# Kernel optimization log

Measured on AMD Instinct MI355X. Metric: run time of the kernel, lower is better.

The kernel has to match this reference:

```python
"""Hybrid diffusion / flow-matching backbone over latent tokens.

DEPTH layers, each: adaLN-modulated RMSNorm -> ONE combined input projection whose
columns are split among three parallel head groups (differential attention with 2-D
axial rotary | bidirectional HGRN2 gated linear recurrence | FNet 2-D Fourier mixing)
-> concatenation over head groups -> ONE output projection -> gated residual; then
adaLN-modulated RMSNorm -> gated ConvFFN -> gated residual. Context tokens form an
un-noised prefix processed by the same weights (modulated by c_ctx) and read only
context; latent tokens read context + latent.

Inputs:  x (BATCH, SEQ, D_MODEL), c (BATCH, D_MODEL), ctx (BATCH, CTX_LEN, D_MODEL),
         c_ctx (D_MODEL,), per-layer weights stacked over a leading DEPTH axis.
Output:  latent stream (BATCH, SEQ, D_MODEL) after the final RMSNorm.
"""
import math
import jax, jax.numpy as jnp
from jax import lax
import numpy as np

D_MODEL = 1024
BATCH = 8
SEQ = 2048
DEPTH = 2

GRID_W = 64
CTX_LEN = 256
N_HEADS_A = 4
DH_A = 64
DV_A = 2 * DH_A
WIDTH_A = N_HEADS_A * DV_A
N_HEADS_B = 4
DK_B = 64
DV_B = 64
WIDTH_BK = N_HEADS_B * DK_B
WIDTH_B = N_HEADS_B * DV_B
FN_GROUPS = 4
FN_GROUP_DIM = 64
WIDTH_C = FN_GROUPS * FN_GROUP_DIM
MIX_WIDTH = WIDTH_A + WIDTH_B + WIDTH_C
PROJ_SIZES = (WIDTH_A, WIDTH_A, WIDTH_A, WIDTH_BK, WIDTH_BK, WIDTH_BK, WIDTH_B, WIDTH_B, WIDTH_C)
PROJ_WIDTH = 3 * WIDTH_A + 3 * WIDTH_BK + 2 * WIDTH_B + WIDTH_C
D_FF = 2816
CONV_W = 3
Q_BLOCK = 128
CHUNK = 64
ROPE_BASE = 10000.0
EPS = 1e-6


def rms_norm(x, w):
    xf = x.astype(jnp.float32)
    y = xf * lax.rsqrt(jnp.mean(xf * xf, axis=-1, keepdims=True) + EPS)
    return (y * w.astype(jnp.float32)).astype(x.dtype)


def modulate(h, shift, scale):
    return h * (1 + scale) + shift


def flip(a):
    return jnp.flip(a, axis=1)


def axial_rope(rows):
    pos_r = jnp.repeat(jnp.arange(rows), GRID_W).astype(jnp.float32)
    pos_c = jnp.tile(jnp.arange(GRID_W), rows).astype(jnp.float32)
    half = DH_A // 2
    inv_freq = ROPE_BASE ** (-jnp.arange(0, half, 2, dtype=jnp.float32) / half)
    ang_r = pos_r[:, None] * inv_freq
    ang_c = pos_c[:, None] * inv_freq
    ang = jnp.concatenate([ang_r, ang_r, ang_c, ang_c], axis=-1)
    return jnp.cos(ang), jnp.sin(ang)


def _rotate_half(p):
    h = p.shape[-1] // 2
    return jnp.concatenate([-p[..., h:], p[..., :h]], axis=-1)


def apply_axial_rope(t, cos, sin):
    t_row, t_col = jnp.split(t, 2, axis=-1)
    rot = jnp.concatenate([_rotate_half(t_row), _rotate_half(t_col)], axis=-1)
    cos = cos[None, :, None, None, :]
    sin = sin[None, :, None, None, :]
    return (t * cos + rot * sin).astype(t.dtype)


def diff_attend(q, k, v, lam):
    s = jnp.einsum('bqhcd,bkhcd->bhcqk', q, k).astype(jnp.float32) * (DH_A ** -0.5)
    p = jax.nn.softmax(s, axis=-1)
    a = p[:, :, 0] - lam * p[:, :, 1]
    return jnp.einsum('bhqk,bkhd->bqhd', a, v.astype(jnp.float32))


def diff_attend_blocks(q, k, v, lam):
    b, l = q.shape[:2]
    nb = l // Q_BLOCK
    qb = q.reshape(b, nb, Q_BLOCK, N_HEADS_A, 2, DH_A).transpose(1, 0, 2, 3, 4, 5)
    o = lax.map(lambda blk: diff_attend(blk, k, v, lam), qb)
    return o.transpose(1, 0, 2, 3, 4).reshape(b, l, N_HEADS_A, DV_A)


def diff_head_norm(o, w, lam_init):
    b, l = o.shape[:2]
    return (rms_norm(o, w) * (1.0 - lam_init)).reshape(b, l, WIDTH_A)


def log_forget(z, lb):
    zf = z.astype(jnp.float32)
    return jnp.logaddexp(jnp.log(lb), jnp.log1p(-lb) + jax.nn.log_sigmoid(zf))


def hgrn_scan(q, k, v, logf, s0):
    b, l, h, _ = q.shape
    dv = v.shape[-1]
    nc = l // CHUNK

    def chunks(a):
        return a.reshape(b, nc, CHUNK, h, a.shape[-1]).transpose(1, 0, 3, 2, 4)

    lower = jnp.tril(jnp.ones((CHUNK, CHUNK), dtype=bool))[:, :, None]

    def step(state, blk):
        qc, kc, vc, gc = blk
        cum = jnp.cumsum(gc, axis=2)
        rel = jnp.where(lower, cum[:, :, :, None, :] - cum[:, :, None, :, :], -jnp.inf)
        scores = jnp.einsum('bhtd,bhsd,bhtsd->bhts', qc, kc, jnp.exp(rel))
        o = (jnp.einsum('bhts,bhsv->bhtv', scores, vc)
             + jnp.einsum('bhtd,bhdv->bhtv', qc * jnp.exp(cum), state))
        cum_end = cum[:, :, -1:, :]
        state = (jnp.exp(cum_end)[:, :, 0, :, None] * state
                 + jnp.einsum('bhsd,bhsv->bhdv', kc * jnp.exp(cum_end - cum), vc))
        return state, o

    state, o = lax.scan(step, s0, (chunks(q), chunks(k), chunks(v), chunks(logf)))
    return o.transpose(1, 0, 3, 2, 4).reshape(b, l, h, dv), state


def hgrn_final_state(k, v, logf):
    tail = flip(jnp.cumsum(flip(logf), axis=1)) - logf
    return jnp.einsum('blhk,blhv->bhkv', k * jnp.exp(tail), v)


def hgrn_bidir(m, s_fwd, s_bwd):
    o_f, st_f = hgrn_scan(m['qh'], m['kf'], m['vh'], m['gf'], s_fwd)
    o_b, st_b = hgrn_scan(flip(m['qh']), flip(m['kb']), flip(m['vh']), flip(m['gb']), s_bwd)
    return o_f + flip(o_b), st_f, st_b


def hgrn_out(o, og, w):
    b, l = o.shape[:2]
    return (rms_norm(o, w) * jax.nn.silu(og.astype(jnp.float32))).reshape(b, l, WIDTH_B)


def fourier_mix(u, w):
    b, l, _ = u.shape
    ug = u.astype(jnp.float32).reshape(b, l, FN_GROUPS, FN_GROUP_DIM)
    y = jnp.fft.fft2(ug, axes=(1, 3), norm='ortho').real.reshape(b, l, WIDTH_C)
    return y.astype(u.dtype) @ w


def conv_ffn(h, w_up, conv_w, conv_b, w_down):
    u = h @ w_up
    up = jnp.pad(u, ((0, 0), (1, 1), (0, 0)))
    u = up[:, :-2] * conv_w[0] + up[:, 1:-1] * conv_w[1] + up[:, 2:] * conv_w[2] + conv_b
    gate, val = jnp.split(u, 2, axis=-1)
    return (jax.nn.silu(gate) * val) @ w_down


def unpack(p, lb):
    b, l, _ = p.shape
    idx = np.cumsum(PROJ_SIZES)[:-1].tolist()
    qa, ka, va, qh, zf, zb, ih, gh, uf = jnp.split(p, idx, axis=-1)
    gf = log_forget(zf, lb[0]).reshape(b, l, N_HEADS_B, DK_B)
    gb = log_forget(zb, lb[1]).reshape(b, l, N_HEADS_B, DK_B)
    return {
        'qa': qa.reshape(b, l, N_HEADS_A, 2, DH_A),
        'ka': ka.reshape(b, l, N_HEADS_A, 2, DH_A),
        'va': va.reshape(b, l, N_HEADS_A, DV_A),
        'qh': qh.reshape(b, l, N_HEADS_B, DK_B).astype(jnp.float32),
        'gf': gf, 'gb': gb,
        'kf': -jnp.expm1(gf), 'kb': -jnp.expm1(gb),
        'vh': ih.reshape(b, l, N_HEADS_B, DV_B).astype(jnp.float32),
        'og': gh.reshape(b, l, N_HEADS_B, DV_B),
        'uf': uf,
    }


def merge(att, rec, four, w_out, dt):
    return jnp.concatenate([att.astype(dt), rec.astype(dt), four.astype(dt)], axis=-1) @ w_out


def setup_inputs(seed: int = 0) -> dict:
    key = jax.random.key(seed)
    ks = jax.random.split(key, 20)
    f32 = jnp.float32

    def nrm(k, shape, s):
        return s * jax.random.normal(k, shape, f32)

    return {
        'x': nrm(ks[0], (BATCH, SEQ, D_MODEL), 1.0),
        'c': nrm(ks[1], (BATCH, D_MODEL), 1.0),
        'ctx': nrm(ks[2], (BATCH, CTX_LEN, D_MODEL), 1.0),
        'c_ctx': nrm(ks[3], (D_MODEL,), 1.0),
        'w_ada': nrm(ks[4], (DEPTH, D_MODEL, 6 * D_MODEL), 0.5 * D_MODEL ** -0.5),
        'b_ada': nrm(ks[5], (DEPTH, 6 * D_MODEL), 0.02),
        'norm1_w': 1.0 + nrm(ks[6], (DEPTH, D_MODEL), 0.05),
        'norm2_w': 1.0 + nrm(ks[7], (DEPTH, D_MODEL), 0.05),
        'w_in': nrm(ks[8], (DEPTH, D_MODEL, PROJ_WIDTH), D_MODEL ** -0.5),
        'lam_qk': nrm(ks[9], (DEPTH, 4, DH_A), 0.1),
        'subln_w': 1.0 + nrm(ks[10], (DEPTH, DV_A), 0.05),
        'lb_param': nrm(ks[11], (DEPTH, 2, WIDTH_BK), 0.5),
        'hgrn_norm_w': 1.0 + nrm(ks[12], (DEPTH, DV_B), 0.05),
        'w_fnet': nrm(ks[13], (DEPTH, WIDTH_C, WIDTH_C), WIDTH_C ** -0.5),
        'w_out': nrm(ks[14], (DEPTH, MIX_WIDTH, D_MODEL), MIX_WIDTH ** -0.5),
        'w_up': nrm(ks[15], (DEPTH, D_MODEL, 2 * D_FF), D_MODEL ** -0.5),
        'conv_w': jnp.array([0.0, 1.0, 0.0], f32)[None, :, None] + nrm(ks[16], (DEPTH, CONV_W, 2 * D_FF), 0.2),
        'conv_b': nrm(ks[17], (DEPTH, 2 * D_FF), 0.02),
        'w_down': nrm(ks[18], (DEPTH, D_FF, D_MODEL), D_FF ** -0.5),
        'final_norm_w': 1.0 + nrm(ks[19], (D_MODEL,), 0.05),
    }


def reference(x, c, ctx, c_ctx, w_ada, b_ada, norm1_w, norm2_w, w_in, lam_qk, subln_w,
              lb_param, hgrn_norm_w, w_fnet, w_out, w_up, conv_w, conv_b, w_down, final_norm_w):
    b, l, _ = x.shape
    rows = l // GRID_W
    cos, sin = axial_rope(rows)
    lb_all = jnp.cumsum(jax.nn.softmax(lb_param.astype(jnp.float32), axis=0), axis=0)
    lb_all = lb_all - lb_all[0:1]
    c_act = jax.nn.silu(c)
    cc_act = jax.nn.silu(c_ctx)
    xc = ctx
    for li in range(DEPTH):
        last = li == DEPTH - 1
        dt = x.dtype
        mod = c_act @ w_ada[li] + b_ada[li]
        sh1, sc1, g1, sh2, sc2, g2 = jnp.split(mod[:, None, :], 6, axis=-1)
        mod_c = cc_act @ w_ada[li] + b_ada[li]
        sh1c, sc1c, g1c, sh2c, sc2c, g2c = jnp.split(mod_c[None, None, :], 6, axis=-1)
        lam_init = 0.8 - 0.6 * math.exp(-0.3 * li)
        lq1, lk1, lq2, lk2 = lam_qk[li].astype(jnp.float32)
        lam = jnp.exp(jnp.sum(lq1 * lk1)) - jnp.exp(jnp.sum(lq2 * lk2)) + lam_init

        m = unpack(modulate(rms_norm(x, norm1_w[li]), sh1, sc1) @ w_in[li], lb_all[li])
        mc = unpack(modulate(rms_norm(xc, norm1_w[li]), sh1c, sc1c) @ w_in[li], lb_all[li])

        k_all = jnp.concatenate([mc['ka'], apply_axial_rope(m['ka'], cos, sin)], axis=1)
        v_all = jnp.concatenate([mc['va'], m['va']], axis=1)
        att = diff_head_norm(diff_attend_blocks(apply_axial_rope(m['qa'], cos, sin), k_all, v_all, lam),
                             subln_w[li], lam_init)

        if last:
            s_f = hgrn_final_state(mc['kf'], mc['vh'], mc['gf'])
            s_b = hgrn_final_state(flip(mc['kb']), flip(mc['vh']), flip(mc['gb']))
        else:
            zeros = jnp.zeros((xc.shape[0], N_HEADS_B, DK_B, DV_B), jnp.float32)
            o_c, s_f, s_b = hgrn_bidir(mc, zeros, zeros)
        o_l, _, _ = hgrn_bidir(m, s_f, s_b)
        rec = hgrn_out(o_l, m['og'], hgrn_norm_w[li])

        four = fourier_mix(m['uf'], w_fnet[li])

        x = x + g1 * merge(att, rec, four, w_out[li], dt)
        x = x + g2 * conv_ffn(modulate(rms_norm(x, norm2_w[li]), sh2, sc2),
                              w_up[li], conv_w[li], conv_b[li], w_down[li])

        if not last:
            att_c = diff_head_norm(diff_attend(mc['qa'], mc['ka'], mc['va'], lam), subln_w[li], lam_init)
            rec_c = hgrn_out(o_c, mc['og'], hgrn_norm_w[li])
            four_c = fourier_mix(mc['uf'], w_fnet[li])
            xc = xc + g1c * merge(att_c, rec_c, four_c, w_out[li], dt)
            xc = xc + g2c * conv_ffn(modulate(rms_norm(xc, norm2_w[li]), sh2c, sc2c),
                                     w_up[li], conv_w[li], conv_b[li], w_down[li])
    return rms_norm(x, final_norm_w)
```

## Files before the change

kernel.hip:

```cpp
#include <hip/hip_runtime.h>
#include <hip/hip_cooperative_groups.h>
#include <cstdio>
#include <cstdint>
__device__ __forceinline__ int tid_opaque() { int t = threadIdx.x; asm volatile("" : "+v"(t)); return t; }
namespace pg8 {
#define PG8_LAS __attribute__((address_space(3)))
typedef unsigned short bf16_t;
typedef short bf16x8 __attribute__((ext_vector_type(8)));
typedef float f32x4 __attribute__((ext_vector_type(4)));
typedef unsigned u32x4 __attribute__((ext_vector_type(4)));
constexpr int BM = 256, BK = 64, HALF = 128, HTB = HALF * BK * 2  , STAGE_BYTES = 8 * HTB, NXCD = 8, WGM = 8;

__host__ __device__ __forceinline__ int lds_byte(int r, int c) { const int st = (r >> 4) * 2 + (c >> 5), rr = r & 15, cc = c & 31, ob = rr * 64 + cc * 2; return st * 1024 + (ob ^ (((ob >> 9) & 1) << 5)); }
__host__ __device__ __forceinline__ void stage_rc(int b, int& R, int& C) { const int st = b / 1024, sb = b % 1024, swz = sb ^ (((sb >> 9) & 1) << 5); R = (st >> 1) * 16 + swz / 64; C = (st & 1) * 32 + (swz % 64) / 2; }
__host__ __device__ __forceinline__ int perm32(int rho) { const int n = rho >> 4, i = rho & 15; return 8 * (i >> 2) + 4 * n + (i & 3); }

struct Unit { int pm, pn; };
struct Gemm { const bf16_t* A; const bf16_t* Bt; int M, N, K, pad; };

struct StaticOrder {
    int nM, nN, nwg, G, c;
    __host__ __device__ void init(int M, int N, int G_, int c_) { nM = M / BM; nN = N / BM; nwg = nM * nN; G = G_; c = c_; }
    __host__ __device__ bool next(int i, Unit& u) const {
        const long L = (long)i * G + c; if (L >= nwg) return false;
        int wgid = (int)L; { const int q = nwg / NXCD, r = nwg % NXCD, xcd = wgid % NXCD, off = wgid / NXCD; wgid = (xcd < r ? xcd * (q + 1) : r * (q + 1) + (xcd - r) * q) + off; }
        const int nig = WGM * nN, gid = wgid / nig, fm = gid * WGM, gsz = (nM - fm) < WGM ? (nM - fm) : WGM;
        u.pm = fm + ((wgid % nig) % gsz); u.pn = (wgid % nig) / gsz; return true;
    }
    __device__ __forceinline__ void a_ready(const Unit&) const {}
    __device__ __forceinline__ void done(const Unit&) const {}
};

template <class Epi, class Sched, bool ALIGN_EPI = false, bool SP2 = false>
__device__ __forceinline__ void gemm_phase(PG8_LAS unsigned char* lds, const Gemm g, const Sched& S, const Epi& E) {
    const int tid = tid_opaque(), wid = __builtin_amdgcn_readfirstlane(tid >> 6), lane = tid & 63, wr = wid >> 2, wc = wid & 3, fr = lane & 15, fq = lane >> 4;
    const int K = g.K, nt = K / BK;
    unsigned voffA[2], voffB[2];
#pragma unroll
    for (int i = 0; i < 2; ++i) { int R, C; stage_rc(tid * 16 + i * 8192, R, C); const int Rb = Epi::PERM ? ((R & ~31) + perm32(R & 31)) : R;
        voffA[i] = (unsigned)(R * K + C) * 2u; voffB[i] = (unsigned)(Rb * K + C) * 2u; }
    const size_t kstep = (size_t)(BK * 2);
    const size_t hstep = (size_t)HALF * K * 2;
    const size_t tstep = 2 * hstep;
    const unsigned ldsw = (unsigned)wid * 1024u;
    const int aoff = lds_byte(wr * 64 + fr, fq * 8), boff = lds_byte(wc * 32 + fr, fq * 8);
#define PG8_SA(b, h) (((b) * 2 + (h)) * HTB)
#define PG8_SB(b, h) ((4 + (b) * 2 + (h)) * HTB)
#define PG8_STAGE(bufoff, gbase, voff) do { _Pragma("unroll") for (int _i = 0; _i < 2; ++_i) \
        __builtin_amdgcn_global_load_lds((const unsigned*)((const char*)(gbase) + (voff)[_i]), (PG8_LAS unsigned*)(lds + (bufoff) + ldsw + _i * 8192), 16, 0, 0); } while (0)
#define PG8_LDA(dst, b, h) do { _Pragma("unroll") for (int m = 0; m < 4; ++m) _Pragma("unroll") for (int k = 0; k < 2; ++k) dst[m][k] = *(const PG8_LAS bf16x8*)(lds + PG8_SA(b, h) + aoff + m * 2048 + k * 1024); } while (0)
#define PG8_LDB(dst, b, h) do { _Pragma("unroll") for (int n = 0; n < 2; ++n) _Pragma("unroll") for (int k = 0; k < 2; ++k) dst[n][k] = *(const PG8_LAS bf16x8*)(lds + PG8_SB(b, h) + boff + n * 2048 + k * 1024); } while (0)
#define PG8_MMA(ai, bj, At, Bt) do { __builtin_amdgcn_s_setprio(1); _Pragma("unroll") for (int m = 0; m < 4; ++m) _Pragma("unroll") for (int n = 0; n < 2; ++n) _Pragma("unroll") for (int k = 0; k < 2; ++k) \
        acc[ai][bj][m][n] = __builtin_amdgcn_mfma_f32_16x16x32_bf16(Bt[n][k], At[m][k], acc[ai][bj][m][n], 0, 0, 0); __builtin_amdgcn_s_setprio(0); } while (0)
#define PG8_WAIT_V(n) asm volatile("s_waitcnt vmcnt(" #n ")" ::: "memory")
#define PG8_WAIT_L(n) asm volatile("s_waitcnt lgkmcnt(" #n ")" ::: "memory")
#define PG8_BAR __builtin_amdgcn_s_barrier()
#define PG8_SCHED __builtin_amdgcn_sched_barrier(0)
    Unit cur, nxt; int ui = 0;
    if (!S.next(0, cur)) return;
    f32x4 acc[2][2][4][2];
#pragma unroll
    for (int a = 0; a < 2; ++a)
#pragma unroll
        for (int b = 0; b < 2; ++b)
#pragma unroll
            for (int m = 0; m < 4; ++m)
#pragma unroll
                for (int n = 0; n < 2; ++n) acc[a][b][m][n] = (f32x4){0.f, 0.f, 0.f, 0.f};
    bf16x8 At[4][2], B0[2][2], B1[2][2];
    const char* cA = (const char*)g.A + (size_t)cur.pm * tstep; const char* cB = (const char*)g.Bt + (size_t)cur.pn * tstep;
    S.a_ready(cur);
    if constexpr (SP2) {
        PG8_STAGE(PG8_SB(0, 0), cB, voffB); PG8_STAGE(PG8_SB(0, 1), cB + hstep, voffB); PG8_STAGE(PG8_SA(0, 0), cA, voffA); PG8_STAGE(PG8_SA(0, 1), cA + hstep, voffA);
        if (wr == 1) PG8_BAR;
        PG8_WAIT_V(2); PG8_BAR;
        PG8_STAGE(PG8_SB(1, 0), cB + kstep, voffB); PG8_STAGE(PG8_SA(1, 0), cA + kstep, voffA); PG8_STAGE(PG8_SB(1, 1), cB + hstep + kstep, voffB);
        PG8_WAIT_V(6); PG8_BAR;
    } else {
        PG8_STAGE(PG8_SB(0, 0), cB, voffB); PG8_STAGE(PG8_SA(0, 0), cA, voffA); PG8_STAGE(PG8_SB(0, 1), cB + hstep, voffB); PG8_STAGE(PG8_SA(0, 1), cA + hstep, voffA);
        if (wr == 1) PG8_BAR;
        PG8_WAIT_V(4); PG8_BAR;
        PG8_STAGE(PG8_SB(1, 0), cB + kstep, voffB); PG8_STAGE(PG8_SA(1, 0), cA + kstep, voffA); PG8_STAGE(PG8_SB(1, 1), cB + hstep + kstep, voffB);
        PG8_WAIT_V(6); PG8_BAR;
    }
    for (;;) {
        const bool has_next = S.next(ui + 1, nxt);
        const char* nA = has_next ? (const char*)g.A + (size_t)nxt.pm * tstep : cA; const char* nB = has_next ? (const char*)g.Bt + (size_t)nxt.pn * tstep : cB;
        for (int t = 0; t < nt; t += 2) {
            const bool last = (t == nt - 2);
            const char* a1 = cA + (size_t)(t + 1) * kstep;
            const char* a2 = last ? nA : cA + (size_t)(t + 2) * kstep; const char* b2 = last ? nB : cB + (size_t)(t + 2) * kstep;
            const char* a3 = a2 + kstep; const char* b3 = b2 + kstep;
            if (last && has_next) S.a_ready(nxt);
            if constexpr (SP2) {
            PG8_LDB(B0, 0, 0); PG8_LDB(B1, 0, 1); PG8_SCHED; PG8_LDA(At, 0, 0); PG8_STAGE(PG8_SA(1, 1), a1 + hstep, voffA);
            PG8_WAIT_V(8); PG8_WAIT_L(0); PG8_BAR; PG8_MMA(0, 0, At, B0); PG8_MMA(0, 1, At, B1); PG8_BAR; PG8_SCHED;
            PG8_LDA(At, 0, 1); PG8_STAGE(PG8_SB(0, 0), b2, voffB); PG8_STAGE(PG8_SB(0, 1), b2 + hstep, voffB); PG8_STAGE(PG8_SA(0, 0), a2, voffA);
            PG8_WAIT_V(8); PG8_WAIT_L(0); PG8_BAR; PG8_MMA(1, 0, At, B0); PG8_MMA(1, 1, At, B1); PG8_BAR; PG8_SCHED;
            PG8_LDB(B0, 1, 0); PG8_LDB(B1, 1, 1); PG8_SCHED; PG8_LDA(At, 1, 0); PG8_STAGE(PG8_SA(0, 1), a2 + hstep, voffA);
            PG8_WAIT_V(8); PG8_WAIT_L(0); PG8_BAR; PG8_MMA(0, 0, At, B0); PG8_MMA(0, 1, At, B1); PG8_BAR; PG8_SCHED;
            PG8_LDA(At, 1, 1); PG8_STAGE(PG8_SB(1, 0), b3, voffB); PG8_STAGE(PG8_SB(1, 1), b3 + hstep, voffB); PG8_STAGE(PG8_SA(1, 0), a3, voffA);
            PG8_WAIT_V(8); PG8_WAIT_L(0); PG8_BAR; PG8_MMA(1, 0, At, B0); PG8_MMA(1, 1, At, B1); PG8_BAR; PG8_SCHED;
            } else {
            PG8_LDB(B0, 0, 0); PG8_SCHED; PG8_LDA(At, 0, 0); PG8_STAGE(PG8_SA(1, 1), a1 + hstep, voffA);
            PG8_WAIT_L(8); PG8_BAR; PG8_WAIT_L(0); PG8_MMA(0, 0, At, B0); PG8_BAR; PG8_SCHED;
            PG8_LDB(B1, 0, 1); PG8_STAGE(PG8_SB(0, 0), b2, voffB);
            PG8_BAR; PG8_WAIT_L(0); PG8_MMA(0, 1, At, B1); PG8_BAR;
            PG8_LDA(At, 0, 1); PG8_STAGE(PG8_SA(0, 0), a2, voffA);
            PG8_BAR; PG8_WAIT_L(0); PG8_MMA(1, 0, At, B0); PG8_BAR; PG8_SCHED;
            PG8_STAGE(PG8_SB(0, 1), b2 + hstep, voffB);
            PG8_WAIT_V(6); PG8_BAR; PG8_MMA(1, 1, At, B1); PG8_BAR;
            PG8_LDB(B0, 1, 0); PG8_SCHED; PG8_LDA(At, 1, 0); PG8_STAGE(PG8_SA(0, 1), a2 + hstep, voffA);
            PG8_WAIT_L(8); PG8_BAR; PG8_WAIT_L(0); PG8_MMA(0, 0, At, B0); PG8_BAR; PG8_SCHED;
            PG8_LDB(B1, 1, 1); PG8_STAGE(PG8_SB(1, 0), b3, voffB);
            PG8_BAR; PG8_WAIT_L(0); PG8_MMA(0, 1, At, B1); PG8_BAR;
            PG8_LDA(At, 1, 1); PG8_STAGE(PG8_SA(1, 0), a3, voffA);
            PG8_BAR; PG8_WAIT_L(0); PG8_MMA(1, 0, At, B0); PG8_BAR; PG8_SCHED;
            PG8_STAGE(PG8_SB(1, 1), b3 + hstep, voffB);
            PG8_WAIT_V(6); PG8_BAR; PG8_MMA(1, 1, At, B1); PG8_BAR;
            }
        }
        if constexpr (ALIGN_EPI) { if (wr == 0) PG8_BAR; }
        if constexpr (!Epi::AFTER_DRAIN) { E(acc, cur, wr, wc, fr, fq); S.done(cur); }
        if (!has_next) break;
#pragma unroll
        for (int a = 0; a < 2; ++a)
#pragma unroll
            for (int b = 0; b < 2; ++b)
#pragma unroll
                for (int m = 0; m < 4; ++m)
#pragma unroll
                    for (int n = 0; n < 2; ++n) acc[a][b][m][n] = (f32x4){0.f, 0.f, 0.f, 0.f};
        cur = nxt; cA = nA; cB = nB; ++ui;
        if constexpr (ALIGN_EPI) { if (wr == 1) PG8_BAR; }
    }
    PG8_WAIT_V(0);
    if constexpr (!ALIGN_EPI) { if (wr == 0) PG8_BAR; }
    PG8_BAR;
    if constexpr (Epi::AFTER_DRAIN) { E.fused(acc, cur, wr, wc, fr, fq, lds, wid, lane); S.done(cur); }
#undef PG8_SA
#undef PG8_SB
#undef PG8_STAGE
#undef PG8_LDA
#undef PG8_LDB
#undef PG8_MMA
#undef PG8_WAIT_V
#undef PG8_WAIT_L
#undef PG8_BAR
#undef PG8_SCHED
}
}

using pg8::bf16_t; using pg8::bf16x8; using pg8::f32x4;
typedef float f32x16 __attribute__((ext_vector_type(16)));
typedef short s16x4 __attribute__((ext_vector_type(4)));
typedef unsigned u32x4 __attribute__((ext_vector_type(4)));
typedef unsigned u32x2 __attribute__((ext_vector_type(2)));
#define LAS __attribute__((address_space(3)))

constexpr int DM = 1024, NB = 8, SEQ = 2048, CTX = 256, MLAT = NB * SEQ, MCTX = NB * CTX, MTOT = MLAT + MCTX;
constexpr int PW = 3072, DFF = 2816, KEYS = SEQ + CTX, NCH = 36  ;
constexpr float EPS = 1e-6f;
constexpr float QSCALE = 0.125f * 1.4426950408889634f;

constexpr size_t MiB = 1u << 20;
constexpr size_t WS_CTL = 0;
constexpr size_t WS_MOD = 64 * 1024;
constexpr size_t WS_LAM = 512 * 1024;
constexpr size_t WS_LB = WS_LAM + 256;
constexpr size_t WS_ROPE = WS_LB + 4096;
constexpr size_t WS_STATS = 1 * MiB;
constexpr size_t WS_WIN = 4 * MiB;
constexpr size_t WS_WOUT = 16 * MiB;
constexpr size_t WS_WUP = 21 * MiB;
constexpr size_t WS_WDOWN = 32 * MiB;
constexpr size_t WS_DFT = 38 * MiB;
constexpr size_t WS_DFTC = 46 * MiB;
constexpr size_t WS_CTXX = 47 * MiB;
constexpr size_t WS_H = 55 * MiB;
constexpr size_t WS_QA = 91 * MiB;
constexpr size_t WS_KC = 109 * MiB;
constexpr size_t WS_VT = 127 * MiB;
constexpr size_t WS_QH = 145 * MiB;
constexpr size_t WS_VH = 154 * MiB;
constexpr size_t WS_OG = 163 * MiB;
constexpr size_t WS_UU = 172 * MiB;
constexpr size_t WS_GF = 181 * MiB;
constexpr size_t WS_GB = 199 * MiB;
constexpr size_t WS_L = 217 * MiB;
constexpr size_t WS_DC = 235 * MiB;
constexpr size_t WS_BT = 236 * MiB;
constexpr size_t WS_BTC = 244 * MiB;
constexpr size_t WS_FOLD = 245 * MiB;
constexpr size_t WS_G = 91 * MiB;
constexpr size_t WS_UCH = 190 * MiB;
constexpr size_t WS_END = 248 * MiB;

__device__ __forceinline__ bf16_t f2bf(float f) { unsigned u = __float_as_uint(f); return (bf16_t)((u + 0x7fffu + ((u >> 16) & 1u)) >> 16); }
__device__ __forceinline__ float bf2f(bf16_t h) { return __uint_as_float(((unsigned)h) << 16); }
__device__ __forceinline__ unsigned pk2(float lo, float hi) { return (unsigned)f2bf(lo) | ((unsigned)f2bf(hi) << 16); }
__device__ __forceinline__ float silu_f(float v) { return v / (1.f + __expf(-v)); }
__device__ __forceinline__ float wave_sum(float v) {
#pragma unroll
    for (int o = 1; o < 64; o <<= 1) v += __shfl_xor(v, o);
    return v;
}

template <class F> __device__ __forceinline__ void epi_for_each(const f32x4 (&acc)[2][2][4][2], const pg8::Unit& u, int wr, int wc, int fr, int fq, F f) {
#pragma unroll
    for (int ai = 0; ai < 2; ++ai)
#pragma unroll
        for (int m = 0; m < 4; ++m) { const int row = u.pm * 256 + ai * 128 + wr * 64 + m * 16 + fr;
#pragma unroll
            for (int bj = 0; bj < 2; ++bj) { const int col = u.pn * 256 + bj * 128 + wc * 32 + fq * 8;
                float v[8];
#pragma unroll
                for (int e = 0; e < 4; ++e) { v[e] = acc[ai][bj][m][0][e]; v[4 + e] = acc[ai][bj][m][1][e]; }
                f(row, col, v); } }
}
__device__ __forceinline__ void store8_bf16(bf16_t* p, const float* v) { u32x4 w; w.x = pk2(v[0], v[1]); w.y = pk2(v[2], v[3]); w.z = pk2(v[4], v[5]); w.w = pk2(v[6], v[7]); *(u32x4*)p = w; }

struct EpiStoreBf16 {
    static constexpr bool PERM = true, AFTER_DRAIN = false;
    bf16_t* O; int ldc, pad;
    __device__ __forceinline__ void operator()(const f32x4 (&acc)[2][2][4][2], const pg8::Unit& u, int wr, int wc, int fr, int fq) const {
        epi_for_each(acc, u, wr, wc, fr, fq, [&](int row, int col, float* v) __attribute__((always_inline)) { store8_bf16(O + (size_t)row * ldc + col, v); });
    }
};
struct EpiDft {
    static constexpr bool PERM = true, AFTER_DRAIN = false;
    bf16_t* MIX; int rowbase, L;
    __device__ __forceinline__ void operator()(const f32x4 (&acc)[2][2][4][2], const pg8::Unit& u, int wr, int wc, int fr, int fq) const {
        epi_for_each(acc, u, wr, wc, fr, fq, [&](int row, int col, float* v) __attribute__((always_inline)) { const int b = col >> 8, ch = col & 255; store8_bf16(MIX + (size_t)(rowbase + b * L + row) * DM + 768 + ch, v); });
    }
};
struct EpiResid {
    static constexpr bool PERM = true, AFTER_DRAIN = false;
    const float* xin_lat; const float* xin_ctx; float* xout_lat; float* xout_ctx; const float* mod; int goff, pad;
    __device__ __forceinline__ void operator()(const f32x4 (&acc)[2][2][4][2], const pg8::Unit& u, int wr, int wc, int fr, int fq) const {
        const bool ctx = u.pm >= 64; const float* gv = mod + (size_t)(ctx ? 8 : (u.pm >> 3)) * 6144 + goff;
// ... 308 lines not shown
        acc = __builtin_amdgcn_mfma_f32_16x16x32_bf16(a, b, acc, 0, 0, 0);
    }
    return acc;
}
struct HgArgs { const bf16_t* QH; const bf16_t* VH; const bf16_t* OG; const float* GF; const float* GB; bf16_t* L; float* DC; bf16_t* MIX; const float* wn; const float* lb; };
__device__ __forceinline__ void ph_hgrn_h1(unsigned char* lds, const HgArgs& A, int nunits) {
    bf16_t* K2t = (bf16_t*)lds; bf16_t* Vt = K2t + 64 * LS; float (*part)[64] = (float (*)[64])(lds + 2 * 64 * LS * 2);
    const int tid = tid_opaque(), lane = tid & 63, wid = tid >> 6, d = tid & 63, p8 = tid >> 6;
    for (int unit = blockIdx.x; unit < nunits; unit += gridDim.x) {
        const int seq = unit / NCH, cs = unit % NCH, dir = seq & 1, bh = seq >> 1, b = bh >> 2, h = bh & 3;
        const float* G = dir ? A.GB : A.GF; const float lbv = A.lb[dir * 256 + h * 64 + d];
        float g[8], c[8]; int rows[8];
#pragma unroll
        for (int e = 0; e < 8; ++e) { rows[e] = hg_row(b, dir, cs, 8 * p8 + e); g[e] = log_forget(G[(size_t)rows[e] * 256 + h * 64 + d], lbv); }
        c[0] = g[0];
#pragma unroll
        for (int e = 1; e < 8; ++e) c[e] = c[e - 1] + g[e];
        __syncthreads();
        part[p8][d] = c[7];
        __syncthreads();
        float off = 0.f, tot = 0.f;
#pragma unroll
        for (int q = 0; q < 8; ++q) { const float x = part[q][d]; tot += x; if (q < p8) off += x; }
#pragma unroll
        for (int e = 0; e < 8; ++e) { const float cc = c[e] + off; const float k = -expm1f(g[e]); K2t[d * LS + 8 * p8 + e] = f2bf(k * __expf(tot - cc)); }
#pragma unroll
        for (int e = 0; e < 8; ++e) Vt[d * LS + 8 * p8 + e] = A.VH[(size_t)rows[e] * 256 + h * 64 + d];
        if (p8 == 0) A.DC[(size_t)unit * 64 + d] = __expf(tot);
        __syncthreads();
        const int tm = wid >> 1; bf16_t* Lp = A.L + (size_t)unit * 4096;
#pragma unroll
        for (int j = 0; j < 2; ++j) { const int tn = 2 * (wid & 1) + j; f32x4 acc = {0.f, 0.f, 0.f, 0.f};
            acc = mm_tile(Vt, K2t, tm, tn, lane, acc);
#pragma unroll
            for (int r = 0; r < 4; ++r) Lp[(tm * 16 + 4 * (lane >> 4) + r) * 64 + tn * 16 + (lane & 15)] = f2bf(acc[r]); }
    }
}
__device__ __forceinline__ void ph_hgrn_scan(bf16_t* L, const float* DC) {
    for (int idx = blockIdx.x * 512 + tid_opaque(); idx < 64 * 4096; idx += gridDim.x * 512) {
        const int seq = idx >> 12, e = idx & 4095, d = e & 63;
        float S = 0.f;
        for (int cs = 0; cs < NCH; ++cs) { const size_t o = ((size_t)seq * NCH + cs) * 4096 + e; const float lv = bf2f(L[o]); L[o] = f2bf(S); S = DC[((size_t)seq * NCH + cs) * 64 + d] * S + lv; }
    }
}
__device__ __forceinline__ void ph_hgrn_h3(unsigned char* lds, const HgArgs& A, int nlat, int nunits) {
    bf16_t* Q1 = (bf16_t*)lds; bf16_t* K1 = Q1 + 64 * LS; bf16_t* Q2 = K1 + 64 * LS; bf16_t* Vt = Q2 + 64 * LS; bf16_t* St = Vt + 64 * LS; bf16_t* Sm = St + 64 * LS;
    float (*part)[64] = (float (*)[64])(lds + 6 * 64 * LS * 2); float (*Ol)[65] = (float (*)[65])(lds + 6 * 64 * LS * 2 + 8 * 64 * 4);
    const int tid = tid_opaque(), lane = tid & 63, wid = tid >> 6, d = tid & 63, p8 = tid >> 6;
    for (int unit = blockIdx.x; unit < nunits; unit += gridDim.x) {
        int b, h, J; bool ctx;
        if (unit < nlat) { ctx = false; b = unit >> 7; h = (unit >> 5) & 3; J = unit & 31; } else { const int uc = unit - nlat; ctx = true; b = uc >> 4; h = (uc >> 2) & 3; J = uc & 3; }
        for (int dir = 0; dir < 2; ++dir) {
            const int cs = ctx ? (dir ? 3 - J : J) : (dir ? 4 + 31 - J : 4 + J);
            const int seq = (b * 4 + h) * 2 + dir; const float* G = dir ? A.GB : A.GF; const float lbv = A.lb[dir * 256 + h * 64 + d];
            float g[8], c[8]; int rows[8];
#pragma unroll
            for (int e = 0; e < 8; ++e) { rows[e] = hg_row(b, dir, cs, 8 * p8 + e); g[e] = log_forget(G[(size_t)rows[e] * 256 + h * 64 + d], lbv); }
            c[0] = g[0];
#pragma unroll
            for (int e = 1; e < 8; ++e) c[e] = c[e - 1] + g[e];
            __syncthreads();
            part[p8][d] = c[7];
            __syncthreads();
            float off = 0.f, R = 0.f;
#pragma unroll
            for (int q = 0; q < 8; ++q) { const float x = part[q][d]; if (q < 4) R += x; if (q < p8) off += x; }
            const bf16_t* Sp = A.L + ((size_t)seq * NCH + cs) * 4096;
#pragma unroll
            for (int e = 0; e < 8; ++e) { const int i = 8 * p8 + e; const float cc = c[e] + off, k = -expm1f(g[e]), q = bf2f(A.QH[(size_t)rows[e] * 256 + h * 64 + d]);
                Q1[i * LS + d] = f2bf(q * __expf(cc - R)); K1[i * LS + d] = f2bf(k * __expf(R - cc)); Q2[i * LS + d] = f2bf(q * __expf(cc));
                Vt[d * LS + i] = A.VH[(size_t)rows[e] * 256 + h * 64 + d];
                St[i * LS + d] = Sp[i * 64 + d]; }
            __syncthreads();
            const int tm = wid >> 1, q4 = lane >> 4, r16 = lane & 15;
#pragma unroll
            for (int j = 0; j < 2; ++j) { const int tn = 2 * (wid & 1) + j; f32x4 acc = {0.f, 0.f, 0.f, 0.f};
                acc = mm_tile(Q1, K1, tm, tn, lane, acc);
#pragma unroll
                for (int r = 0; r < 4; ++r) { const int t = tm * 16 + 4 * q4 + r, s = tn * 16 + r16; Sm[t * LS + s] = f2bf(s <= t ? acc[r] : 0.f); } }
            __syncthreads();
#pragma unroll
            for (int j = 0; j < 2; ++j) { const int tn = 2 * (wid & 1) + j; f32x4 acc = {0.f, 0.f, 0.f, 0.f};
                acc = mm_tile(Sm, Vt, tm, tn, lane, acc);
                acc = mm_tile(Q2, St, tm, tn, lane, acc);
#pragma unroll
                for (int r = 0; r < 4; ++r) { const int t = tm * 16 + 4 * q4 + r, v = tn * 16 + r16;
                    if (dir == 0) Ol[t][v] = acc[r]; else Ol[63 - t][v] += acc[r]; } }
            __syncthreads();
        }
        {
            const int tk = tid >> 3, v0 = (tid & 7) * 8; const int row = ctx ? MLAT + b * CTX + J * 64 + tk : b * SEQ + J * 64 + tk;
            float o[8], ss = 0.f;
#pragma unroll
            for (int e = 0; e < 8; ++e) { o[e] = Ol[tk][v0 + e]; ss += o[e] * o[e]; }
            ss += __shfl_xor(ss, 1); ss += __shfl_xor(ss, 2); ss += __shfl_xor(ss, 4);
            const float rstd = rsqrtf(ss * (1.f / 64.f) + EPS);
            const u32x4 ogw = *(const u32x4*)(A.OG + (size_t)row * 256 + h * 64 + v0);
            const unsigned og[4] = {ogw.x, ogw.y, ogw.z, ogw.w};
#pragma unroll
            for (int e = 0; e < 8; ++e) { const float gt = __uint_as_float((e & 1) ? (og[e >> 1] & 0xffff0000u) : (og[e >> 1] << 16)); o[e] = o[e] * rstd * A.wn[v0 + e] * gt; }
            store8_bf16(A.MIX + (size_t)row * DM + 512 + h * 64 + v0, o);
        }
    }
}

__device__ __forceinline__ void dftprep_unit(unsigned char* lds, const bf16_t* UU, int rowbase, int L, bf16_t* Bt, int unit) {
    float (*F)[256] = (float (*)[256])lds; float (*T)[64] = (float (*)[64])(lds + 32 * 256 * 4);
    const int tid = tid_opaque(), ntile = L / 32, b = unit / ntile, k0 = (unit % ntile) * 32, hL = L / 2;
    __syncthreads();
    if (tid < 64) { float s, c; sincospif((float)tid / 32.f, &s, &c); T[0][tid] = c * 0.125f; T[1][tid] = s * 0.125f; }
    for (int i = tid; i < 32 * 256; i += 512) { const int r = i >> 8, ch = i & 255, kk = k0 + r; const int k = kk <= hL ? kk : kk - hL;
        const float a = bf2f(UU[(size_t)(rowbase + b * L + k) * 256 + ch]);
        float f;
        if (k == 0 || k == hL) f = a; else { const float bb = bf2f(UU[(size_t)(rowbase + b * L + L - k) * 256 + ch]); f = kk <= hL ? a + bb : a - bb; }
        F[r][ch] = f; }
    __syncthreads();
    const int ch = tid >> 1, half = tid & 1, g = ch >> 6, cp = ch & 63;
    float o[16];
#pragma unroll
    for (int i = 0; i < 16; ++i) o[i] = 0.f;
    for (int c = 0; c < 64; ++c) { const int ph = (c * cp) & 63; const float tc = T[0][ph], ts = T[1][ph];
#pragma unroll
        for (int i = 0; i < 16; ++i) { const int r = 16 * half + i; o[i] += F[r][g * 64 + c] * ((k0 + r) <= hL ? tc : ts); } }
    bf16_t* op = Bt + (size_t)(b * 256 + ch) * L + k0 + 16 * half;
    store8_bf16(op, o); store8_bf16(op + 8, o + 8);
}

__device__ __forceinline__ void ph_convgate(const bf16_t* U, int nrows, int seqlen, const float* conv_w, const float* conv_b, bf16_t* G, int grow0) {
    for (int idx = blockIdx.x * 512 + tid_opaque(); idx < nrows * 352; idx += gridDim.x * 512) {
        const int r = idx / 352, j0 = (idx % 352) * 8;
        const int t = r % seqlen; const bool hp = t > 0, hn = t < seqlen - 1;
        const int cg = (j0 >> 7) * 256 + (j0 & 127), cv = cg + 128;
        float og[8];
        const bf16_t* up = U + (size_t)r * 5632;
        u32x4 z; z.x = z.y = z.z = z.w = 0u;
        const u32x4 g1 = *(const u32x4*)(up + cg), v1 = *(const u32x4*)(up + cv);
        const u32x4 g0 = hp ? *(const u32x4*)(up - 5632 + cg) : z, v0 = hp ? *(const u32x4*)(up - 5632 + cv) : z;
        const u32x4 g2 = hn ? *(const u32x4*)(up + 5632 + cg) : z, v2 = hn ? *(const u32x4*)(up + 5632 + cv) : z;
        const unsigned G0[4] = {g0.x, g0.y, g0.z, g0.w}, G1[4] = {g1.x, g1.y, g1.z, g1.w}, G2[4] = {g2.x, g2.y, g2.z, g2.w};
        const unsigned V0[4] = {v0.x, v0.y, v0.z, v0.w}, V1[4] = {v1.x, v1.y, v1.z, v1.w}, V2[4] = {v2.x, v2.y, v2.z, v2.w};
#pragma unroll
        for (int e = 0; e < 8; ++e) {
            const int jg = j0 + e, jv = DFF + j0 + e;
#define UNPK(W) __uint_as_float((e & 1) ? (W[e >> 1] & 0xffff0000u) : (W[e >> 1] << 16))
            const float a = conv_w[jg] * UNPK(G0) + conv_w[2 * DFF + jg] * UNPK(G1) + conv_w[4 * DFF + jg] * UNPK(G2) + conv_b[jg];
            const float c = conv_w[jv] * UNPK(V0) + conv_w[2 * DFF + jv] * UNPK(V1) + conv_w[4 * DFF + jv] * UNPK(V2) + conv_b[jv];
#undef UNPK
            og[e] = silu_f(a) * c;
        }
        store8_bf16(G + (size_t)(grow0 + r) * DFF + j0, og);
    }
}

#define XB_TMO      128
#define XB_XCNT(j)  (256  + 64 * (j))
#define XB_XSUB(j)  (1280 + 64 * (j))
#define XB_XGEN(j)  (2304 + 64 * (j))
#define XB_TOP      3328
#define XB_TOPGEN   3392
#define XCD_BAR_WORDS 3456
#define XB_SPIN_CAP (1u << 18)

__device__ __forceinline__ unsigned xb_ld(unsigned* p)              { return __hip_atomic_load(p, __ATOMIC_RELAXED, __HIP_MEMORY_SCOPE_AGENT); }
__device__ __forceinline__ unsigned xb_add(unsigned* p, unsigned v) { return __hip_atomic_fetch_add(p, v, __ATOMIC_RELAXED, __HIP_MEMORY_SCOPE_AGENT); }
__device__ __forceinline__ unsigned xb_xcc_id() { return (unsigned)__builtin_amdgcn_s_getreg((3 << 11) | 20) & 0xFu; }
#define XB_SPIN(cond, bar) do { unsigned _sp = 0; while (cond) { __builtin_amdgcn_s_sleep(1); \
    if ((++_sp & 255u) == 0u) { if (xb_ld(&(bar)[XB_TMO])) break; if (_sp > XB_SPIN_CAP) { atomicAdd(&(bar)[XB_TMO], 1u); break; } } } } while (0)

struct XcdBarrier {
    unsigned* bar; unsigned x;
    volatile LAS unsigned* st;
};

__device__ __forceinline__ XcdBarrier xcd_barrier_post(unsigned* bar, volatile LAS unsigned* st) {
    XcdBarrier b; b.bar = bar; b.x = xb_xcc_id(); b.st = st;
    if (threadIdx.x == 0) (void)xb_add(&bar[XB_XCNT(b.x)], 1u);
    return b;
}
__device__ __forceinline__ void xcd_barrier_complete(unsigned* bar, unsigned x, unsigned& nloc, unsigned& nx) {
    const unsigned G = gridDim.x * gridDim.y * gridDim.z;
    unsigned sum, cnt, mine, sp = 0u;
    for (;;) {
        sum = 0u; cnt = 0u; mine = 0u;
#pragma unroll
        for (unsigned j = 0; j < 16; ++j) { const unsigned c = xb_ld(&bar[XB_XCNT(j)]); sum += c; cnt += (c > 0u) ? 1u : 0u; mine = (j == x) ? c : mine; }
        if (sum == G) break;
        __builtin_amdgcn_s_sleep(1);
        if ((++sp & 255u) == 0u) { if (xb_ld(&bar[XB_TMO])) break; if (sp > XB_SPIN_CAP) { atomicAdd(&bar[XB_TMO], 1u); break; } }
    }
    nloc = mine > 0u ? mine : 1u; nx = cnt > 0u ? cnt : 1u;
}

__device__ __forceinline__ void xcd_barrier(const XcdBarrier& b) {
    asm volatile("s_waitcnt vmcnt(0)" ::: "memory");
    __syncthreads();
    if (threadIdx.x == 0) {
        unsigned* bar = b.bar;
        __builtin_amdgcn_s_waitcnt(0);
        unsigned nloc = b.st[0], nx = b.st[1];
        if (nloc == 0u) { xcd_barrier_complete(bar, b.x, nloc, nx); b.st[0] = nloc; b.st[1] = nx; }
        const unsigned old = xb_add(&bar[XB_XSUB(b.x)], 1u);
        const unsigned gen = old / nloc;
        if (old + 1u == (gen + 1u) * nloc) {
            __builtin_amdgcn_fence(__ATOMIC_RELEASE, "agent");
            asm volatile("s_waitcnt vmcnt(0)" ::: "memory");
            const unsigned og = xb_add(&bar[XB_TOP], 1u);
            const unsigned tg = og / nx;
            if (og + 1u == (tg + 1u) * nx) xb_add(&bar[XB_TOPGEN], 1u);
            else XB_SPIN(xb_ld(&bar[XB_TOPGEN]) == tg, bar);
            __builtin_amdgcn_fence(__ATOMIC_ACQUIRE, "agent");
            xb_add(&bar[XB_XGEN(b.x)], 1u);
            asm volatile("s_waitcnt vmcnt(0)" ::: "memory");
        } else {
            XB_SPIN(xb_ld(&bar[XB_XGEN(b.x)]) == gen, bar);
            __builtin_amdgcn_fence(__ATOMIC_ACQUIRE, "agent");
            asm volatile("s_waitcnt vmcnt(0)" ::: "memory");
        }
    }
    __syncthreads();
}

#define REP_PRO 1
#define REP_NORM 1
#define REP_INPROJ 1
#define REP_A1 1
#define REP_H1 1
#define REP_PREP 1
#define REP_A2 1
#define REP_DFT 1
#define REP_H3 1
#define REP_UP 1
#define REP_CG 1
#define REP_SYNC 1
namespace cg = cooperative_groups;
constexpr int LDS_XB = pg8::STAGE_BYTES;
constexpr int LDS_BYTES = pg8::STAGE_BYTES + 256;
__global__ void __launch_bounds__(512, 2) mega_fwd(P p) {
    extern __shared__ __attribute__((aligned(16))) unsigned char lds[];
    cg::grid_group grid = cg::this_grid();
    float* out = p.out;
    float* MOD = WSP(float, WS_MOD); float* LAM = WSP(float, WS_LAM); float* LB = WSP(float, WS_LB); float* ROPE = WSP(float, WS_ROPE); float* STATS = WSP(float, WS_STATS);
    bf16_t* WIN = WSP(bf16_t, WS_WIN); bf16_t* WOUT = WSP(bf16_t, WS_WOUT); bf16_t* WUP = WSP(bf16_t, WS_WUP); bf16_t* WDOWN = WSP(bf16_t, WS_WDOWN);
    bf16_t* DFT = WSP(bf16_t, WS_DFT); bf16_t* DFTC = WSP(bf16_t, WS_DFTC); float* CTXX = WSP(float, WS_CTXX); bf16_t* H = WSP(bf16_t, WS_H); bf16_t* MIX = H;
    bf16_t* QA = WSP(bf16_t, WS_QA); bf16_t* KC = WSP(bf16_t, WS_KC); bf16_t* VT = WSP(bf16_t, WS_VT); bf16_t* QH = WSP(bf16_t, WS_QH); bf16_t* VH = WSP(bf16_t, WS_VH);
    bf16_t* OG = WSP(bf16_t, WS_OG); bf16_t* UU = WSP(bf16_t, WS_UU); float* GF = WSP(float, WS_GF); float* GB = WSP(float, WS_GB);
    bf16_t* LBUF = WSP(bf16_t, WS_L); float* DC = WSP(float, WS_DC); bf16_t* BT = WSP(bf16_t, WS_BT); bf16_t* BTC = WSP(bf16_t, WS_BTC);
    bf16_t* GBUF = WSP(bf16_t, WS_G); bf16_t* UCH = WSP(bf16_t, WS_UCH);
    const int G = gridDim.x, bid = blockIdx.x;
    if (tid_opaque() < 64) ((LAS unsigned*)(lds + LDS_XB))[tid_opaque()] = 0u;
    __syncthreads();
    const XcdBarrier bar = xcd_barrier_post(WSP(unsigned, WS_CTL), (volatile LAS unsigned*)(lds + LDS_XB));

    for (int rep = 0; rep < REP_PRO; ++rep) ph_prologue(p, lds);
    grid.sync();
    for (int li = 0; li < 2; ++li) {
        const bool last = li == 1; const float* mod = MOD + (size_t)li * 9 * 6144;
        const float* xl = li == 0 ? p.x : (const float*)out; const float* xc = li == 0 ? p.ctx : (const float*)CTXX;
        for (int rep = 0; rep < REP_NORM; ++rep) ph_normmod(xl, xc, p.norm1_w + li * DM, mod, H, 0, MTOT);
        if (li == 1) for (int u = bid; u < TU_WUP + TU_WDOWN; u += G) ffn_weight_units(p, lds, 1, u);
        xcd_barrier(bar);
        { pg8::Gemm g{H, WIN + (size_t)li * PW * DM, MTOT, PW, DM, 0}; EpiInProj E{QA, KC, VT, QH, VH, OG, UU, GF, GB, ROPE, LB + li * 512}; for (int rep = 0; rep < REP_INPROJ; ++rep) ph_gemm(lds, g, E); }
        xcd_barrier(bar);
        const AttnArgs AA{QA, KC, VT, STATS, MIX, LAM + li, p.subln_w + li * 128, 256, last ? 256 : 288};
        const HgArgs HA{QH, VH, OG, GF, GB, LBUF, DC, MIX, p.hgrn_norm_w + li * 64, LB + li * 512};
        for (int rep = 0; rep < REP_A1; ++rep) for (int u = bid; u < AA.nunits; u += G) attn_unit<1>(lds, AA, u);
        __syncthreads();
        for (int rep = 0; rep < REP_H1; ++rep) ph_hgrn_h1(lds, HA, 64 * NCH);
        for (int rep = 0; rep < REP_PREP; ++rep) for (int u = bid; u < NB * SEQ / 32; u += G) dftprep_unit(lds, UU, 0, SEQ, BT, u);
        if (!last) for (int u = bid; u < NB * CTX / 32; u += G) dftprep_unit(lds, UU, MLAT, CTX, BTC, u);
        xcd_barrier(bar);
        for (int rep = 0; rep < REP_A2; ++rep) for (int u = bid; u < AA.nunits; u += G) attn_unit<2>(lds, AA, u);
        ph_hgrn_scan(LBUF, DC);
        __syncthreads();
        { pg8::Gemm g{DFT, BT, SEQ, NB * 256, SEQ, 0}; EpiDft E{MIX, 0, SEQ}; for (int rep = 0; rep < REP_DFT; ++rep) ph_gemm(lds, g, E); }
        if (!last) { pg8::Gemm g{DFTC, BTC, CTX, NB * 256, CTX, 0}; EpiDft E{MIX, MLAT, CTX}; ph_gemm(lds, g, E); }
        xcd_barrier(bar);
        for (int rep = 0; rep < REP_H3; ++rep) ph_hgrn_h3(lds, HA, 1024, last ? 1024 : 1024 + 128);
        for (int rep = 0; rep < REP_SYNC; ++rep) xcd_barrier(bar);
        const int Mff = last ? MLAT : MTOT;
        { pg8::Gemm g{MIX, WOUT + (size_t)li * DM * DM, Mff, DM, DM, 0}; EpiResid E{xl, xc, out, CTXX, mod, 2048, 0}; ph_gemm(lds, g, E); }
        xcd_barrier(bar);
        ph_normmod(out, CTXX, p.norm2_w + li * DM, mod, H, 3072, Mff);
        xcd_barrier(bar);
        for (int r0 = 0; r0 < Mff; r0 += 4096) {
            const int nr = (Mff - r0) < 4096 ? (Mff - r0) : 4096;
            { pg8::Gemm g{H + (size_t)r0 * DM, WUP, nr, 2 * DFF, DM, 0}; EpiStoreBf16 E{UCH, 2 * DFF, 0}; for (int rep = 0; rep < REP_UP; ++rep) ph_gemm(lds, g, E); }
            xcd_barrier(bar);
            for (int rep = 0; rep < REP_CG; ++rep) ph_convgate(UCH, nr, r0 < MLAT ? SEQ : CTX, p.conv_w + (size_t)li * 3 * 2 * DFF, p.conv_b + (size_t)li * 2 * DFF, GBUF, r0);
            xcd_barrier(bar);
        }
        { pg8::Gemm g{GBUF, WDOWN, Mff, DM, DFF, 0}; EpiResid E{out, CTXX, out, CTXX, mod, 5120, 0}; ph_gemm(lds, g, E); }
        xcd_barrier(bar);
    }
    ph_finalnorm(out, p.final_norm_w, MLAT);
}

extern "C" void kernel_launch(void* const* d_in, const int* in_sizes, int n_in, void* d_out, int out_size, void* d_ws, size_t ws_size, hipStream_t stream) {
    static int grid = 0;
    if (grid == 0) {
        if (n_in != 20 || ws_size < WS_END || out_size != MLAT * DM) { fprintf(stderr, "kernel_launch: unexpected sizes (n_in %d, ws %zu, out %d)\n", n_in, ws_size, out_size); grid = -1; return; }
        int dev = 0, cus = 0, per_cu = 0;
        (void)hipGetDevice(&dev); (void)hipDeviceGetAttribute(&cus, hipDeviceAttributeMultiprocessorCount, dev);
        (void)hipFuncSetAttribute((const void*)mega_fwd, hipFuncAttributeMaxDynamicSharedMemorySize, LDS_BYTES);
        if (hipOccupancyMaxActiveBlocksPerMultiprocessor(&per_cu, (const void*)mega_fwd, 512, LDS_BYTES) != hipSuccess || per_cu < 1) { fprintf(stderr, "kernel_launch: occupancy query failed (%d)\n", per_cu); per_cu = 1; }
        (void)hipGetLastError();
        if (per_cu > 1) per_cu = 1;
        grid = cus * per_cu;
    }
    if (grid < 0) return;
    if (hipMemsetAsync(d_ws, 0, 64 * 1024, stream) != hipSuccess) { fprintf(stderr, "kernel_launch: hipMemsetAsync failed\n"); return; }
    P p{};
    const float** pp = (const float**)&p;
    for (int i = 0; i < 20; ++i) pp[i] = (const float*)d_in[i];
    p.out = (float*)d_out; p.ws = (unsigned char*)d_ws;
    void* args[] = {&p};
    hipError_t e = hipLaunchCooperativeKernel((const void*)mega_fwd, dim3(grid), dim3(512), args, LDS_BYTES, stream);
    if (e != hipSuccess) fprintf(stderr, "kernel_launch: cooperative launch failed: %s (grid %d)\n", hipGetErrorString(e), grid);
}
```

Measured before the change: 2.956 ms.

## Fuse depthwise conv-gate into up-projection GEMM epilogue with overlapping row tiles

Replaces the separate up-projection GEMM, its bf16 store of the intermediate and the conv-gate pass with one GEMM whose epilogue applies the 3-tap depthwise conv, bias and SiLU gating directly. Latent tiles overlap by two rows (254 useful rows per 256-row tile) so each tile can compute its conv locally, with edge rows exchanged through LDS and neighbours within a tile taken via DPP lane shifts. This removes the round trip of the 2*DFF intermediate through global memory and a grid barrier per chunk. In exchange the GEMM does some redundant work on overlap rows and the epilogue is heavier, and the interleaved gate/value column permutation has to line up for the fusion to be correct.

```diff
diff --git a/kernel.hip b/kernel.hip
--- a/kernel.hip
+++ b/kernel.hip
@@ -27,6 +27,7 @@
         const int nig = WGM * nN, gid = wgid / nig, fm = gid * WGM, gsz = (nM - fm) < WGM ? (nM - fm) : WGM;
         u.pm = fm + ((wgid % nig) % gsz); u.pn = (wgid % nig) / gsz; return true;
     }
+    __device__ __forceinline__ long a_off(int pm, size_t tstep) const { return (long)pm * (long)tstep; }
     __device__ __forceinline__ void a_ready(const Unit&) const {}
     __device__ __forceinline__ void done(const Unit&) const {}
 };
@@ -68,7 +69,7 @@
 #pragma unroll
                 for (int n = 0; n < 2; ++n) acc[a][b][m][n] = (f32x4){0.f, 0.f, 0.f, 0.f};
     bf16x8 At[4][2], B0[2][2], B1[2][2];
-    const char* cA = (const char*)g.A + (size_t)cur.pm * tstep; const char* cB = (const char*)g.Bt + (size_t)cur.pn * tstep;
+    const char* cA = (const char*)g.A + S.a_off(cur.pm, tstep); const char* cB = (const char*)g.Bt + (size_t)cur.pn * tstep;
     S.a_ready(cur);
     if constexpr (SP2) {
         PG8_STAGE(PG8_SB(0, 0), cB, voffB); PG8_STAGE(PG8_SB(0, 1), cB + hstep, voffB); PG8_STAGE(PG8_SA(0, 0), cA, voffA); PG8_STAGE(PG8_SA(0, 1), cA + hstep, voffA);
@@ -85,7 +86,7 @@
     }
     for (;;) {
         const bool has_next = S.next(ui + 1, nxt);
-        const char* nA = has_next ? (const char*)g.A + (size_t)nxt.pm * tstep : cA; const char* nB = has_next ? (const char*)g.Bt + (size_t)nxt.pn * tstep : cB;
+        const char* nA = has_next ? (const char*)g.A + S.a_off(nxt.pm, tstep) : cA; const char* nB = has_next ? (const char*)g.Bt + (size_t)nxt.pn * tstep : cB;
         for (int t = 0; t < nt; t += 2) {
             const bool last = (t == nt - 2);
             const char* a1 = cA + (size_t)(t + 1) * kstep;
@@ -700,6 +701,79 @@
     }
 }
 
+
+extern __shared__ __attribute__((aligned(16))) unsigned char g_lds[];
+constexpr int LDS_XB = pg8::STAGE_BYTES;
+constexpr int LDS_EDGE = pg8::STAGE_BYTES + 256;
+constexpr int LDS_BYTES = LDS_EDGE + 17 * 2 * 256 * 2;
+constexpr int UP_LAT_TILES = NB * 9;
+struct UpOrder : pg8::StaticOrder {
+    __device__ __forceinline__ long a_off(int pm, size_t) const { const int row0 = pm < UP_LAT_TILES ? (pm / 9) * SEQ + 254 * (pm % 9) - 1 : MLAT + (pm - UP_LAT_TILES) * CTX; return (long)row0 * (DM * 2); }
+};
+__device__ __forceinline__ float dpp_shr1(float v) { return __builtin_bit_cast(float, __builtin_amdgcn_update_dpp(0, __builtin_bit_cast(int, v), 0x111, 0xf, 0xf, true)); }
+__device__ __forceinline__ float dpp_shl1(float v) { return __builtin_bit_cast(float, __builtin_amdgcn_update_dpp(0, __builtin_bit_cast(int, v), 0x101, 0xf, 0xf, true)); }
+struct EpiConvGate {
+    static constexpr bool PERM = true, AFTER_DRAIN = false;
+    bf16_t* G; const float* cw; const float* cb;
+    __device__ __forceinline__ void operator()(const f32x4 (&acc)[2][2][4][2], const pg8::Unit& u, int wr, int wc, int fr, int fq) const {
+        LAS unsigned char* eb = (LAS unsigned char*)g_lds + LDS_EDGE;
+        int seqrow0, tbase, seqlen, rlo, rhi;
+        if (u.pm < UP_LAT_TILES) { const int s = u.pm / 9, t = u.pm % 9; seqrow0 = s * SEQ; tbase = 254 * t - 1; seqlen = SEQ; rlo = 1; rhi = 254; }
+        else { seqrow0 = MLAT + (u.pm - UP_LAT_TILES) * CTX; tbase = 0; seqlen = CTX; rlo = 0; rhi = 255; }
+        const int colw = wc * 32 + fq * 8;
+        unsigned ebo = (unsigned)((4 * wr * 2 * 256 + colw) * 2); asm volatile("" : "+v"(ebo));
+        LAS unsigned char* const ebl = eb + ebo; LAS unsigned char* const ebw = ebl + (fr == 15 ? 512 : 0);
+        if (fr == 0 || fr == 15) {
+            const int which = fr == 15 ? 1 : 0;
+#pragma unroll
+            for (int ai = 0; ai < 2; ++ai)
+#pragma unroll
+                for (int m = 0; m < 4; ++m) {
+#pragma unroll
+                    for (int bj = 0; bj < 2; ++bj) { u32x4 w; w.x = pk2(acc[ai][bj][m][0][0], acc[ai][bj][m][0][1]); w.y = pk2(acc[ai][bj][m][0][2], acc[ai][bj][m][0][3]);
+                        w.z = pk2(acc[ai][bj][m][1][0], acc[ai][bj][m][1][1]); w.w = pk2(acc[ai][bj][m][1][2], acc[ai][bj][m][1][3]);
+                        *(LAS u32x4*)(ebw + ((8 * ai + m) * 2 * 256 + bj * 128) * 2) = w; } }
+        }
+        asm volatile("s_waitcnt lgkmcnt(0)" ::: "memory"); __builtin_amdgcn_s_barrier(); asm volatile("" ::: "memory");
+#pragma unroll
+        for (int n = 0; n < 2; ++n) {
+            const int j = u.pn * 128 + colw + 4 * n;
+            const f32x4 g0 = *(const f32x4*)(cw + j), g1 = *(const f32x4*)(cw + 2 * DFF + j), g2 = *(const f32x4*)(cw + 4 * DFF + j), gb = *(const f32x4*)(cb + j);
+            const f32x4 v0 = *(const f32x4*)(cw + DFF + j), v1 = *(const f32x4*)(cw + 3 * DFF + j), v2 = *(const f32x4*)(cw + 5 * DFF + j), vb = *(const f32x4*)(cb + DFF + j);
+#pragma unroll
+            for (int ai = 0; ai < 2; ++ai)
+#pragma unroll
+                for (int m = 0; m < 4; ++m) {
+                    const int blk = 8 * ai + 4 * wr + m, r = 16 * blk + fr, tpos = tbase + r;
+                    constexpr int dummy = 0; (void)dummy; const int lb = 8 * ai + m;
+                    const u32x2 pg = *(const LAS u32x2*)(ebl + (((lb - 1) * 2 + 1) * 256 + 4 * n) * 2), pv = *(const LAS u32x2*)(ebl + (((lb - 1) * 2 + 1) * 256 + 128 + 4 * n) * 2);
+                    const u32x2 ng = *(const LAS u32x2*)(ebl + (((lb + 1) * 2 + 0) * 256 + 4 * n) * 2), nv = *(const LAS u32x2*)(ebl + (((lb + 1) * 2 + 0) * 256 + 128 + 4 * n) * 2);
+                    const bool first = tpos == 0, lastp = tpos == seqlen - 1;
+                    float o[4];
+#pragma unroll
+                    for (int e = 0; e < 4; ++e) {
+                        const float cg = acc[ai][0][m][n][e], cv = acc[ai][1][m][n][e];
+                        const unsigned wpg = e < 2 ? pg.x : pg.y, wpv = e < 2 ? pv.x : pv.y, wng = e < 2 ? ng.x : ng.y, wnv = e < 2 ? nv.x : nv.y;
+                        const float epg = __uint_as_float((e & 1) ? (wpg & 0xffff0000u) : (wpg << 16)), epv = __uint_as_float((e & 1) ? (wpv & 0xffff0000u) : (wpv << 16));
+                        const float eng = __uint_as_float((e & 1) ? (wng & 0xffff0000u) : (wng << 16)), env = __uint_as_float((e & 1) ? (wnv & 0xffff0000u) : (wnv << 16));
+                        float sg = dpp_shr1(cg), sv = dpp_shr1(cv), lg = dpp_shl1(cg), lv = dpp_shl1(cv);
+                        asm volatile("" : "+v"(sg), "+v"(sv), "+v"(lg), "+v"(lv));
+                        float pgv = fr == 0 ? epg : sg, pvv = fr == 0 ? epv : sv;
+                        float ngv = fr == 15 ? eng : lg, nvv = fr == 15 ? env : lv;
+                        if (first) { pgv = 0.f; pvv = 0.f; }
+                        if (lastp) { ngv = 0.f; nvv = 0.f; }
+                        const float a = g0[e] * pgv + g1[e] * cg + g2[e] * ngv + gb[e];
+                        const float c = v0[e] * pvv + v1[e] * cv + v2[e] * nvv + vb[e];
+                        o[e] = silu_f(a) * c;
+                    }
+                    asm volatile("" : "+v"(o[0]), "+v"(o[1]), "+v"(o[2]), "+v"(o[3]));
+                    if (r >= rlo && r <= rhi && tpos < seqlen) { u32x2 pk; pk.x = pk2(o[0], o[1]); pk.y = pk2(o[2], o[3]); *(u32x2*)(G + (size_t)(seqrow0 + tpos) * DFF + j) = pk; }
+                    asm volatile("" ::: "memory");
+                }
+        }
+    }
+};
+
 #define XB_TMO      128
 #define XB_XCNT(j)  (256  + 64 * (j))
 #define XB_XSUB(j)  (1280 + 64 * (j))
@@ -781,10 +855,9 @@
 #define REP_CG 1
 #define REP_SYNC 1
 namespace cg = cooperative_groups;
-constexpr int LDS_XB = pg8::STAGE_BYTES;
-constexpr int LDS_BYTES = pg8::STAGE_BYTES + 256;
+
 __global__ void __launch_bounds__(512, 2) mega_fwd(P p) {
-    extern __shared__ __attribute__((aligned(16))) unsigned char lds[];
+    unsigned char* const lds = g_lds;
     cg::grid_group grid = cg::this_grid();
     float* out = p.out;
     float* MOD = WSP(float, WS_MOD); float* LAM = WSP(float, WS_LAM); float* LB = WSP(float, WS_LB); float* ROPE = WSP(float, WS_ROPE); float* STATS = WSP(float, WS_STATS);
@@ -830,13 +903,11 @@
         xcd_barrier(bar);
         ph_normmod(out, CTXX, p.norm2_w + li * DM, mod, H, 3072, Mff);
         xcd_barrier(bar);
-        for (int r0 = 0; r0 < Mff; r0 += 4096) {
-            const int nr = (Mff - r0) < 4096 ? (Mff - r0) : 4096;
-            { pg8::Gemm g{H + (size_t)r0 * DM, WUP, nr, 2 * DFF, DM, 0}; EpiStoreBf16 E{UCH, 2 * DFF, 0}; for (int rep = 0; rep < REP_UP; ++rep) ph_gemm(lds, g, E); }
-            xcd_barrier(bar);
-            for (int rep = 0; rep < REP_CG; ++rep) ph_convgate(UCH, nr, r0 < MLAT ? SEQ : CTX, p.conv_w + (size_t)li * 3 * 2 * DFF, p.conv_b + (size_t)li * 2 * DFF, GBUF, r0);
-            xcd_barrier(bar);
-        }
+        { const int ntile = last ? UP_LAT_TILES : UP_LAT_TILES + NB;
+          pg8::Gemm g{H, WUP, ntile * 256, 2 * DFF, DM, 0}; EpiConvGate E{GBUF, p.conv_w + (size_t)li * 3 * 2 * DFF, p.conv_b + (size_t)li * 2 * DFF};
+          UpOrder S; S.init(g.M, g.N, G, bid);
+          for (int rep = 0; rep < REP_UP; ++rep) pg8::gemm_phase<EpiConvGate, UpOrder, true, true>((LAS unsigned char*)lds, g, S, E); }
+        xcd_barrier(bar);
         { pg8::Gemm g{GBUF, WDOWN, Mff, DM, DFF, 0}; EpiResid E{out, CTXX, out, CTXX, mod, 5120, 0}; ph_gemm(lds, g, E); }
         xcd_barrier(bar);
     }
```

Result: faster. 2.715 ms (-8.2%).
